# Performance work log

Hardware: AMD Instinct MI355X
Metric: run time of the kernel (lower is better)

## Reference

```python
"""Two layers of a conditioned hybrid decoder trunk (Griffin-style parallel gated merge of
three token mixers + squared-ReLU MLP), run for a prompt group and a sample group that
share the same weights.

Per layer (pre-RMSNorm, adaLN shift/scale/gate from the per-sequence conditioning c):
  h  = RMSNorm(x) * (1 + scale1) + shift1
  z  = h @ w_in  (ONE combined projection; columns split among all mixers + merge gates)
  A: RG-LRU  : causal depthwise conv(width 4, bias) -> block-diagonal r/i gates ->
               h_t = a_t h_{t-1} + sqrt(1-a_t^2) (i_t x_t),  a_t = sigmoid(L)^(8 r_t)
  B: chunk MLP (gMLP spatial gating): u * (tril(W_s) LN(v) + b), chunks of 128 positions,
               16 channel groups each with its own 128x128 position-mixing matrix
  C: short gated conv (LFM2 style): B * conv_w3(C * x_c)
  merged = sum_b sigmoid(g_b) * (y_b @ w_br_b);  x += gate1 * (merged @ w_o)
  x += gate2 * (relu(RMSNorm(x)*(1+scale2)+shift2 @ w_ff1)^2 @ w_ff2)
Final RMSNorm.

Inputs: x_prompt (BATCH, SEQ, D_MODEL), x_sample (DEC_BATCH, DEC_SEQ, D_MODEL),
  c_prompt (BATCH, D_MODEL), c_sample (DEC_BATCH, D_MODEL),
  state_lru_h (DEPTH, DEC_BATCH, W_A), state_lru_conv (DEPTH, DEC_BATCH, 3, W_A),
  state_sconv (DEPTH, DEC_BATCH, 2, W_C), then weights (leading DEPTH axis).
Returns the tuple:
  y_prompt (BATCH, SEQ, D_MODEL), y_sample (DEC_BATCH, DEC_SEQ, D_MODEL),
  new_lru_h_prompt (DEPTH, BATCH, W_A), new_lru_conv_prompt (DEPTH, BATCH, 3, W_A),
  new_sconv_prompt (DEPTH, BATCH, 2, W_C),
  new_lru_h_sample (DEPTH, DEC_BATCH, W_A), new_lru_conv_sample (DEPTH, DEC_BATCH, 3, W_A),
  new_sconv_sample (DEPTH, DEC_BATCH, 2, W_C),
  new_chunk_v_sample (DEPTH, DEC_BATCH, DEC_SEQ, W_B)  (normalised v rows of the new chunk)
"""
import jax, jax.numpy as jnp
from jax import lax
import numpy as np

D_MODEL = 1024
BATCH = 8
SEQ = 2048
DEPTH = 2
DEC_BATCH = 128
DEC_SEQ = 8

W_A = D_MODEL
H_A = 16
HD_A = W_A // H_A
CONV_A = 4
LRU_C = 8.0
W_B = D_MODEL
G_B = 16
GD_B = W_B // G_B
CHUNK = 128
W_C = D_MODEL
CONV_C = 3
D_FF = 4 * D_MODEL
N_MOD = 6
IN_SPLITS = (W_A, W_B, W_B, W_C, W_C, W_C, D_MODEL, D_MODEL, D_MODEL)
IN_COLS = sum(IN_SPLITS)
EPS = 1e-6


def rmsnorm(x, g):
    xf = x.astype(jnp.float32)
    y = xf * lax.rsqrt(jnp.mean(xf * xf, axis=-1, keepdims=True) + EPS)
    return (y * g.astype(jnp.float32)).astype(x.dtype)


def layernorm(x, g, b):
    xf = x.astype(jnp.float32)
    mu = jnp.mean(xf, axis=-1, keepdims=True)
    var = jnp.mean(jnp.square(xf - mu), axis=-1, keepdims=True)
    y = (xf - mu) * lax.rsqrt(var + EPS)
    return (y * g.astype(jnp.float32) + b.astype(jnp.float32)).astype(x.dtype)


def causal_conv(x, prev, w, b=None):
    """Depthwise causal conv. x (B,T,C), prev (B,K-1,C) past inputs, w (K,C).
    y_t = sum_k w[k] * x_{t-(K-1)+k}. Returns y and the last K-1 input rows."""
    K = w.shape[0]
    T = x.shape[1]
    xp = jnp.concatenate([prev.astype(x.dtype), x], axis=1)
    y = xp[:, 0:T] * w[0]
    for k in range(1, K):
        y = y + xp[:, k:k + T] * w[k]
    if b is not None:
        y = y + b
    return y, xp[:, -(K - 1):]


def rg_lru(xc, h0, wa, ba, wx, bx, lam):
    """Real-gated linear recurrent unit over positions. xc (B,T,W), h0 (B,W)."""
    B, T, W = xc.shape
    xh = xc.reshape(B, T, H_A, HD_A)
    gate_r = jax.nn.sigmoid(jnp.einsum('bthi,hij->bthj', xh, wa).reshape(B, T, W) + ba)
    gate_i = jax.nn.sigmoid(jnp.einsum('bthi,hij->bthj', xh, wx).reshape(B, T, W) + bx)
    log_a = -LRU_C * gate_r.astype(jnp.float32) * jax.nn.softplus(-lam.astype(jnp.float32))
    a = jnp.exp(log_a)
    mult = jnp.sqrt(-jnp.expm1(2.0 * log_a))
    bterm = mult * (gate_i * xc).astype(jnp.float32)
    bterm = bterm.at[:, 0].add(a[:, 0] * h0.astype(jnp.float32))

    def combine(left, right):
        al, bl = left
        ar, br = right
        return al * ar, ar * bl + br

    _, hs = lax.associative_scan(combine, (a, bterm), axis=1)
    return hs.astype(xc.dtype), hs[:, -1]


def chunk_mix(v, ws, bs):
    """Causal chunked position mixing. v (B,T,W_B); ws (G_B,CHUNK,CHUNK); bs (G_B,CHUNK).
    Chunks start at positions that are multiples of CHUNK (T counted from a chunk start)."""
    B, T, W = v.shape
    n_chunks = -(-T // CHUNK)
    t_pad = n_chunks * CHUNK
    vp = jnp.pad(v, ((0, 0), (0, t_pad - T), (0, 0)))
    vr = vp.reshape(B, n_chunks, CHUNK, G_B, GD_B)
    mask = jnp.tril(jnp.ones((CHUNK, CHUNK), dtype=bool))
    wm = jnp.where(mask[None], ws, jnp.zeros((), ws.dtype))
    out = jnp.einsum('gts,bnsgc->bntgc', wm, vr) + jnp.transpose(bs)[None, None, :, :, None]
    return out.reshape(B, t_pad, W)[:, :T]


def trunk_layer(x, c, h0, lconv0, sconv0, w_ada, b_ada, g_norm1, g_norm2, w_in,
                lru_conv_w, lru_conv_b, lru_wa, lru_ba, lru_wx, lru_bx, lru_lambda,
                cm_ln_g, cm_ln_b, cm_ws, cm_bs, sc_conv_w,
                w_br_a, w_br_b, w_br_c, w_o, w_ff1, w_ff2):
    mod = jax.nn.silu(c) @ w_ada + b_ada
    shift1, scale1, gate1, shift2, scale2, gate2 = [m[:, None, :] for m in jnp.split(mod, N_MOD, axis=-1)]

    h = rmsnorm(x, g_norm1) * (1.0 + scale1) + shift1
    z = h @ w_in
    idx = np.cumsum(IN_SPLITS)[:-1].tolist()
    xa, u, v, gb, gc, xc, g_a, g_b, g_c = jnp.split(z, idx, axis=-1)

    xa_c, lconv_new = causal_conv(xa, lconv0, lru_conv_w, lru_conv_b)
    ya, h_last = rg_lru(xa_c, h0, lru_wa, lru_ba, lru_wx, lru_bx, lru_lambda)

    vn = layernorm(v, cm_ln_g, cm_ln_b)
    yb = u * chunk_mix(vn, cm_ws, cm_bs)

    q = gc * xc
    qc, sconv_new = causal_conv(q, sconv0, sc_conv_w)
    yc = gb * qc

    merged = (jax.nn.sigmoid(g_a) * (ya @ w_br_a)
              + jax.nn.sigmoid(g_b) * (yb @ w_br_b)
              + jax.nn.sigmoid(g_c) * (yc @ w_br_c))
    x = x + gate1 * (merged @ w_o)

    h2 = rmsnorm(x, g_norm2) * (1.0 + scale2) + shift2
    ff = jnp.square(jax.nn.relu(h2 @ w_ff1)) @ w_ff2
    x = x + gate2 * ff
    return x, h_last, lconv_new, sconv_new, vn


def setup_inputs(seed: int = 0) -> dict:
    key = jax.random.key(seed)
    ks = iter(jax.random.split(key, 40))
    f32 = jnp.float32

    def nrm(shape, scale):
        return jax.random.normal(next(ks), shape, f32) * scale

    a_init = jax.random.uniform(next(ks), (DEPTH, W_A), f32, 0.9, 0.999)
    inp = {
        "x_prompt": nrm((BATCH, SEQ, D_MODEL), 1.0),
        "x_sample": nrm((DEC_BATCH, DEC_SEQ, D_MODEL), 1.0),
        "c_prompt": nrm((BATCH, D_MODEL), 1.0),
        "c_sample": nrm((DEC_BATCH, D_MODEL), 1.0),
        "state_lru_h": nrm((DEPTH, DEC_BATCH, W_A), 0.5),
        "state_lru_conv": nrm((DEPTH, DEC_BATCH, CONV_A - 1, W_A), 1.0),
        "state_sconv": nrm((DEPTH, DEC_BATCH, CONV_C - 1, W_C), 1.0),
        "w_ada": nrm((DEPTH, D_MODEL, N_MOD * D_MODEL), D_MODEL ** -0.5),
        "b_ada": nrm((DEPTH, N_MOD * D_MODEL), 0.01),
        "g_norm1": 1.0 + nrm((DEPTH, D_MODEL), 0.02),
        "g_norm2": 1.0 + nrm((DEPTH, D_MODEL), 0.02),
        "g_final": 1.0 + nrm((D_MODEL,), 0.02),
        "w_in": nrm((DEPTH, D_MODEL, IN_COLS), D_MODEL ** -0.5),
        "lru_conv_w": nrm((DEPTH, CONV_A, W_A), CONV_A ** -0.5),
        "lru_conv_b": nrm((DEPTH, W_A), 0.01),
        "lru_wa": nrm((DEPTH, H_A, HD_A, HD_A), HD_A ** -0.5),
        "lru_ba": nrm((DEPTH, W_A), 0.01),
        "lru_wx": nrm((DEPTH, H_A, HD_A, HD_A), HD_A ** -0.5),
        "lru_bx": nrm((DEPTH, W_A), 0.01),
        "lru_lambda": jnp.log(a_init) - jnp.log1p(-a_init),
        "cm_ln_g": 1.0 + nrm((DEPTH, W_B), 0.02),
        "cm_ln_b": nrm((DEPTH, W_B), 0.01),
        "cm_ws": nrm((DEPTH, G_B, CHUNK, CHUNK), CHUNK ** -0.5),
        "cm_bs": 1.0 + nrm((DEPTH, G_B, CHUNK), 0.01),
        "sc_conv_w": nrm((DEPTH, CONV_C, W_C), CONV_C ** -0.5),
        "w_br_a": nrm((DEPTH, W_A, D_MODEL), W_A ** -0.5),
        "w_br_b": nrm((DEPTH, W_B, D_MODEL), W_B ** -0.5),
        "w_br_c": nrm((DEPTH, W_C, D_MODEL), W_C ** -0.5),
        "w_o": nrm((DEPTH, D_MODEL, D_MODEL), D_MODEL ** -0.5),
        "w_ff1": nrm((DEPTH, D_MODEL, D_FF), D_MODEL ** -0.5),
        "w_ff2": nrm((DEPTH, D_FF, D_MODEL), D_FF ** -0.5),
    }
    return inp


def reference(x_prompt, x_sample, c_prompt, c_sample, state_lru_h, state_lru_conv, state_sconv,
              w_ada, b_ada, g_norm1, g_norm2, g_final, w_in, lru_conv_w, lru_conv_b,
              lru_wa, lru_ba, lru_wx, lru_bx, lru_lambda, cm_ln_g, cm_ln_b, cm_ws, cm_bs,
              sc_conv_w, w_br_a, w_br_b, w_br_c, w_o, w_ff1, w_ff2):
    xp, xs = x_prompt, x_sample
    bp = x_prompt.shape[0]
    hp_l, lcp_l, scp_l = [], [], []
    hs_l, lcs_l, scs_l, vs_l = [], [], [], []
    for l in range(DEPTH):
        weights = (w_ada[l], b_ada[l], g_norm1[l], g_norm2[l], w_in[l],
                   lru_conv_w[l], lru_conv_b[l], lru_wa[l], lru_ba[l], lru_wx[l], lru_bx[l],
                   lru_lambda[l], cm_ln_g[l], cm_ln_b[l], cm_ws[l], cm_bs[l], sc_conv_w[l],
                   w_br_a[l], w_br_b[l], w_br_c[l], w_o[l], w_ff1[l], w_ff2[l])
        h0p = jnp.zeros((bp, W_A), jnp.float32)
        lc0p = jnp.zeros((bp, CONV_A - 1, W_A), xp.dtype)
        sc0p = jnp.zeros((bp, CONV_C - 1, W_C), xp.dtype)
        xp, hp, lcp, scp, _vp = trunk_layer(xp, c_prompt, h0p, lc0p, sc0p, *weights)
        hp_l.append(hp); lcp_l.append(lcp); scp_l.append(scp)
        xs, hs, lcs, scs, vs = trunk_layer(xs, c_sample, state_lru_h[l], state_lru_conv[l],
                                           state_sconv[l], *weights)
        hs_l.append(hs); lcs_l.append(lcs); scs_l.append(scs); vs_l.append(vs)
    y_prompt = rmsnorm(xp, g_final)
    y_sample = rmsnorm(xs, g_final)
    return (y_prompt, y_sample,
            jnp.stack(hp_l), jnp.stack(lcp_l), jnp.stack(scp_l),
            jnp.stack(hs_l), jnp.stack(lcs_l), jnp.stack(scs_l), jnp.stack(vs_l))
```

## Files before the change

kernel.hip:

```cpp
#include <hip/hip_runtime.h>
#include <hip/hip_cooperative_groups.h>
#include <cstdio>
#include <cstdint>
namespace cg = cooperative_groups;

#define LAS __attribute__((address_space(3)))
typedef unsigned short bf16_t;
typedef short bf16x8 __attribute__((ext_vector_type(8)));
typedef float f32x4 __attribute__((ext_vector_type(4)));
typedef float f32x2 __attribute__((ext_vector_type(2)));
typedef unsigned u32x4 __attribute__((ext_vector_type(4)));
typedef unsigned u32x2 __attribute__((ext_vector_type(2)));
typedef int i32x4 __attribute__((ext_vector_type(4)));
typedef int i32x8 __attribute__((ext_vector_type(8)));

constexpr int D = 1024, NBATCH = 136, MH = 8704, MT = 17408, INC = 9216, DFF = 4096;
constexpr float EPS = 1e-6f;
constexpr size_t O_YP = 0, O_HP = 17825792, O_LCP = O_HP + 16384, O_SCP = O_LCP + 49152, O_HS = O_SCP + 32768,
                 O_LCS = O_HS + 262144, O_SCS = O_LCS + 786432, O_VS = O_SCS + 524288;
constexpr size_t WS_WIN = 0;
constexpr size_t WS_WBR = WS_WIN + 2ull * 6144 * 1024 * 2;
constexpr size_t WS_WO3 = WS_WBR + 2ull * 3 * 1024 * 1024 * 2;
constexpr size_t WS_WF1 = WS_WO3 + 2ull * 1024 * 1024 * 2;
constexpr size_t WS_WF2 = WS_WF1 + 2ull * 4096 * 1024 * 2;
// ... 182 lines not shown
#pragma unroll
            for (int m = 0; m < 4; ++m)
#pragma unroll
                for (int n = 0; n < 2; ++n) acc[a][b][m][n] = (f32x4){0.f, 0.f, 0.f, 0.f};
    i32x8 At[4], B0[2], B1[2];
    int f8sc = 0x7C7C7C7C;
    asm volatile("" : "+v"(f8sc));
    const char* cA = (const char*)(g.A + (size_t)cur.g * g.a_gs) + (size_t)cur.pm * 2 * hA + (size_t)cur.k0 * kstep;
    const char* cB = (const char*)(g.Bt + (size_t)cur.g * g.b_gs) + (size_t)cur.pn * 2 * hB + (size_t)cur.k0 * kstep;
    PG8_STAGE(PG8_SB(0, 0), cB, voffB); PG8_STAGE(PG8_SB(0, 1), cB + hB, voffB); PG8_STAGE(PG8_SA(0, 0), cA, voffA); PG8_STAGE(PG8_SA(0, 1), cA + hA, voffA);
    if (wr == 1) PG8_BAR;
    PG8_WAIT_V(2); PG8_BAR;
    PG8_STAGE(PG8_SB(1, 0), cB + kstep, voffB); PG8_STAGE(PG8_SA(1, 0), cA + kstep, voffA); PG8_STAGE(PG8_SB(1, 1), cB + hB + kstep, voffB);
    PG8_WAIT_V(6); PG8_BAR;
    for (;;) {
        const bool has_next = S.next(ui + 1, nxt);
        const char* nA = has_next ? (const char*)(g.A + (size_t)nxt.g * g.a_gs) + (size_t)nxt.pm * 2 * hA + (size_t)nxt.k0 * kstep : cA;
        const char* nB = has_next ? (const char*)(g.Bt + (size_t)nxt.g * g.b_gs) + (size_t)nxt.pn * 2 * hB + (size_t)nxt.k0 * kstep : cB;
        const int nt = cur.nkt;
        for (int t = 0; t < nt; t += 2) {
            const bool last = (t == nt - 2);
            const char* a1 = cA + (size_t)(t + 1) * kstep;
            const char* a2 = last ? nA : cA + (size_t)(t + 2) * kstep; const char* b2 = last ? nB : cB + (size_t)(t + 2) * kstep;
            const char* a3 = a2 + kstep; const char* b3 = b2 + kstep;
            PG8_LDB(B0, 0, 0); PG8_LDB(B1, 0, 1); PG8_SCHED; PG8_LDA(At, 0, 0); PG8_STAGE(PG8_SA(1, 1), a1 + hA, voffA);
            PG8_WAIT_V(8); PG8_WAIT_L(0); PG8_BAR; PG8_MMA(0, 0, At, B0); PG8_MMA(0, 1, At, B1); PG8_BAR; PG8_SCHED;
            PG8_LDA(At, 0, 1); PG8_STAGE(PG8_SB(0, 0), b2, voffB); PG8_STAGE(PG8_SB(0, 1), b2 + hB, voffB); PG8_STAGE(PG8_SA(0, 0), a2, voffA);
            PG8_WAIT_V(8); PG8_WAIT_L(0); PG8_BAR; PG8_MMA(1, 0, At, B0); PG8_MMA(1, 1, At, B1); PG8_BAR; PG8_SCHED;
            PG8_LDB(B0, 1, 0); PG8_LDB(B1, 1, 1); PG8_SCHED; PG8_LDA(At, 1, 0); PG8_STAGE(PG8_SA(0, 1), a2 + hA, voffA);
            PG8_WAIT_V(8); PG8_WAIT_L(0); PG8_BAR; PG8_MMA(0, 0, At, B0); PG8_MMA(0, 1, At, B1); PG8_BAR; PG8_SCHED;
            PG8_LDA(At, 1, 1); PG8_STAGE(PG8_SB(1, 0), b3, voffB); PG8_STAGE(PG8_SB(1, 1), b3 + hB, voffB); PG8_STAGE(PG8_SA(1, 0), a3, voffA);
            PG8_WAIT_V(8); PG8_WAIT_L(0); PG8_BAR; PG8_MMA(1, 0, At, B0); PG8_MMA(1, 1, At, B1); PG8_BAR; PG8_SCHED;
        }
        if (wr == 0) PG8_BAR;
        if constexpr (F8) asm volatile("s_nop 15\n\ts_nop 15" ::: "memory");
        E(acc, cur, wr, wc, fr, fq);
        if (!has_next) break;
#pragma unroll
        for (int a = 0; a < 2; ++a)
#pragma unroll
            for (int b = 0; b < 2; ++b)
#pragma unroll
                for (int m = 0; m < 4; ++m)
#pragma unroll
                    for (int n = 0; n < 2; ++n) acc[a][b][m][n] = (f32x4){0.f, 0.f, 0.f, 0.f};
        cur = nxt; cA = nA; cB = nB; ++ui;
        if (wr == 1) PG8_BAR;
    }
    PG8_WAIT_V(0);
    PG8_BAR;
#undef PG8_SA
#undef PG8_SB
#undef PG8_STAGE
#undef PG8_LDA
#undef PG8_LDB
#undef PG8_MMA
#undef PG8_WAIT_V
#undef PG8_WAIT_L
#undef PG8_BAR
#undef PG8_SCHED
}
}
using pg8::Unit;
typedef f32x4 AccT[2][2][4][2];

#define EPI_FOR_ROWS _Pragma("unroll") for (int ai = 0; ai < 2; ++ai) _Pragma("unroll") for (int m = 0; m < 4; ++m)
#define EPI_R (u.pm * 256 + ai * 128 + wr * 64 + m * 16 + fr)

struct EpiMod {
    float* mod; const float* b_ada;
    __device__ __forceinline__ void operator()(const AccT& acc, const Unit& u, int wr, int wc, int fr, int fq) const {
        EPI_FOR_ROWS { const int r = EPI_R;
            if (r < NBATCH) {
#pragma unroll
                for (int bj = 0; bj < 2; ++bj) {
                    const int c0 = u.pn * 256 + bj * 128 + wc * 32 + 8 * fq;
                    const f32x4 b0 = *(const f32x4*)(b_ada + c0), b1 = *(const f32x4*)(b_ada + c0 + 4);
                    *(f32x4*)(mod + (size_t)r * 12288 + c0) = acc[ai][bj][m][0] + b0; *(f32x4*)(mod + (size_t)r * 12288 + c0 + 4) = acc[ai][bj][m][1] + b1;
                }
            }
        }
    }
};
__device__ __forceinline__ void derive_pass(KP p) {
    const int gt = blockIdx.x * 512 + opaque_tid(), NGT = gridDim.x * 512;
    const float* mod = (const float*)(p->ws + WS_MOD); bf16_t* sha = (bf16_t*)(p->ws + WS_SHA); float* gb = (float*)(p->ws + WS_GB);
    for (int i = gt; i < 2 * 2 * NBATCH * 256; i += NGT) {
        const int k = (i & 255) * 4, r = (i >> 8) % NBATCH, q = (i >> 8) / NBATCH, L = q >> 1, which = q & 1;
        const float* mr = mod + (size_t)r * 12288 + L * 6144 + which * 3072 + k;
        const f32x4 sh = *(const f32x4*)mr, sc = *(const f32x4*)(mr + 1024);
        const f32x4 gn = *(const f32x4*)(p->in[which ? 10 : 9] + L * 1024 + k);
        (void)sh; (void)sha;
        *(f32x4*)(gb + ((size_t)q * NBATCH + r) * 1024 + k) = gn * (sc + 1.f);
    }
}
struct EpiSW {
    float* o; int ld;
    __device__ __forceinline__ void operator()(const AccT& acc, const Unit& u, int wr, int wc, int fr, int fq) const {
        EPI_FOR_ROWS { const int r = EPI_R;
            if (r < NBATCH) {
#pragma unroll
                for (int bj = 0; bj < 2; ++bj) { float* p = o + (size_t)r * ld + u.pn * 256 + bj * 128 + wc * 32 + 8 * fq;
                    *(f32x4*)p = acc[ai][bj][m][0]; *(f32x4*)(p + 4) = acc[ai][bj][m][1]; }
            }}
    }
};
struct EpiG1 {
    bf16_t* Z; const float* rss; const float* sw; int h; float* vs; int pn0;
    __device__ __forceinline__ void operator()(const AccT& acc, const Unit& u, int wr, int wc, int fr, int fq) const {
        const int pn_ = u.pn + pn0;
        const bool gate = pn_ >= 24, vcol = (pn_ >> 2) == 2, fastb = u.pm < 32;
        const int colb = pn_ * 256 + wc * 32 + 8 * fq;
        f32x4 swv[2][2];
        if (fastb) { const float* swr = sw + (size_t)(4 * h + (u.pm >> 3)) * INC + colb;
#pragma unroll
            for (int bj = 0; bj < 2; ++bj) { swv[bj][0] = *(const f32x4*)(swr + bj * 128); swv[bj][1] = *(const f32x4*)(swr + bj * 128 + 4); } }
        EPI_FOR_ROWS { const int r = EPI_R;
            const f32x4 q = *(const f32x4*)(rss + (size_t)r * 16 + 4 * fq);
            float ssum = (q[0] + q[1]) + (q[2] + q[3]); ssum += __shfl_xor(ssum, 16); ssum += __shfl_xor(ssum, 32);
            const float rstd = __builtin_amdgcn_rsqf(ssum * (1.f / 1024.f) + EPS);
            if (!fastb) { const float* swr = sw + (size_t)batch_of(grow_of(r, h)) * INC + colb;
#pragma unroll
                for (int bj = 0; bj < 2; ++bj) { swv[bj][0] = *(const f32x4*)(swr + bj * 128); swv[bj][1] = *(const f32x4*)(swr + bj * 128 + 4); } }
            bf16_t* zr = Z + (size_t)r * INC + colb;
            float ls = 0.f, lq = 0.f;
#pragma unroll
            for (int bj = 0; bj < 2; ++bj) {
                f32x4 v0 = acc[ai][bj][m][0] * rstd + swv[bj][0], v1 = acc[ai][bj][m][1] * rstd + swv[bj][1];
                if (gate) {
#pragma unroll
                    for (int e = 0; e < 4; ++e) { v0[e] = sigm(v0[e]); v1[e] = sigm(v1[e]); } }
                u32x4 w; w.x = pk2(v0[0], v0[1]); w.y = pk2(v0[2], v0[3]); w.z = pk2(v1[0], v1[1]); w.w = pk2(v1[2], v1[3]);
                *(u32x4*)(zr + bj * 128) = w;
                if (vcol) {
#pragma unroll
                    for (int e = 0; e < 4; ++e) { ls += v0[e] + v1[e]; lq += v0[e] * v0[e] + v1[e] * v1[e]; }
                }
            }
            if (vcol) {
                ls += __shfl_xor(ls, 16); ls += __shfl_xor(ls, 32); lq += __shfl_xor(lq, 16); lq += __shfl_xor(lq, 32);
                if (fq == 0) *(f32x2*)(vs + (size_t)r * 32 + ((pn_ & 3) * 4 + wc) * 2) = (f32x2){ls, lq};
            }
        }
    }
};
struct EpiGate {
    bf16_t* Z; const float* rss; const float* sw; int h;
    __device__ __forceinline__ void operator()(const AccT& acc, const Unit& u, int wr, int wc, int fr, int fq) const {
        const int colb = (24 + u.pn) * 256 + wc * 32 + 8 * fq;
        EPI_FOR_ROWS { const int r = EPI_R;
            const f32x4 q = *(const f32x4*)(rss + (size_t)r * 16 + 4 * fq);
            float ssum = (q[0] + q[1]) + (q[2] + q[3]); ssum += __shfl_xor(ssum, 16); ssum += __shfl_xor(ssum, 32);
            const float rstd = __builtin_amdgcn_rsqf(ssum * (1.f / 1024.f) + EPS);
            const float* swr = sw + (size_t)batch_of(grow_of(r, h)) * INC + colb;
            bf16_t* zr = Z + (size_t)r * INC + colb;
#pragma unroll
            for (int bj = 0; bj < 2; ++bj) {
                const f32x4 s0 = *(const f32x4*)(swr + bj * 128), s1 = *(const f32x4*)(swr + bj * 128 + 4);
                f32x4 v0 = acc[ai][bj][m][0] * rstd + s0, v1 = acc[ai][bj][m][1] * rstd + s1;
#pragma unroll
                for (int e = 0; e < 4; ++e) { v0[e] = sigm(v0[e]); v1[e] = sigm(v1[e]); }
                u32x4 w; w.x = pk2(v0[0], v0[1]); w.y = pk2(v0[2], v0[3]); w.z = pk2(v1[0], v1[1]); w.w = pk2(v1[2], v1[3]);
                *(u32x4*)(zr + bj * 128) = w;
            }
        }
    }
};
struct EpiBR {
    bf16_t* Z;
    __device__ __forceinline__ void operator()(const AccT& acc, const Unit& u, int wr, int wc, int fr, int fq) const {
        EPI_FOR_ROWS { const int r = EPI_R;
            bf16_t* gp = Z + (size_t)r * INC + 6144 + u.g * 1024 + u.pn * 256 + wc * 32 + 8 * fq;
#pragma unroll
            for (int bj = 0; bj < 2; ++bj) {
                const u32x4 gw = *(const u32x4*)(gp + bj * 128);
// ... 146 lines not shown
__device__ __forceinline__ void tr_job(const float* W, int K, int N, bf16_t* WT, int ldt, int ncopy, int copy_stride, int gw, int NGW, float* scr, int lane, int ldw = 0) {
    if (ldw == 0) ldw = N;
    const int nblk = N / 32, items = (K / 64) * nblk;
    f32x4 ta[8], tb[8];
    int it = gw; bool ha = it < items;
    if (ha) TR_LOAD(ta, W, ldw, (it / nblk) * 64, (it % nblk) * 32);
    for (;;) {
        const int itb = it + NGW; const bool hb = itb < items;
        if (hb) TR_LOAD(tb, W, ldw, (itb / nblk) * 64, (itb % nblk) * 32);
        if (!ha) break;
        tr_store(ta, WT, ldt, (it / nblk) * 64, (it % nblk) * 32, scr, lane, ncopy, copy_stride);
        it = itb + NGW; ha = it < items;
        if (ha) TR_LOAD(ta, W, ldw, (it / nblk) * 64, (it % nblk) * 32);
        if (!hb) break;
        tr_store(tb, WT, ldt, (itb / nblk) * 64, (itb % nblk) * 32, scr, lane, ncopy, copy_stride);
    }
}
__device__ __forceinline__ void p0_convert(KP p, unsigned char* smem, int part, int wblk, int nblk) {
    const int tid = opaque_tid(), lane = tid & 63, wave = tid >> 6;
    const int gw = wblk * 8 + wave, NGW = nblk * 8;
    float* scr = (float*)(smem + wave * 8448);
    unsigned char* ws = p->ws;
    const int gt = wblk * 512 + tid, NGT = nblk * 512;
    if (part == 0) {
        for (int l = 0; l < 2; ++l) tr_job(p->in[7] + (size_t)l * 1024 * 6144, 1024, 6144, (bf16_t*)(ws + WS_Z) + (size_t)l * 6144 * 1024, 1024, 1, 0, (gw + 832 * l) % NGW, NGW, scr, lane);
        for (int i = gt; i < 256 * 1024 / 8; i += NGT) {
            const int row = i >> 7, k = (i & 127) * 8;
            u32x4 o = {0u, 0u, 0u, 0u};
            if (row < NBATCH) {
                const float* c = row < 8 ? p->in[2] + (size_t)row * 1024 + k : p->in[3] + (size_t)(row - 8) * 1024 + k;
                float f[8];
#pragma unroll
                for (int e = 0; e < 8; ++e) { const float v = c[e]; f[e] = v * sigm(v); }
                o = pack8(f);
            }
            *(u32x4*)((bf16_t*)(ws + WS_CA) + (size_t)row * 1024 + k) = o;
        }
        return;
    }
    for (int l = 0; l < 2; ++l) {
        tr_job(p->in[12] + (size_t)l * 1024 * INC, 1024, 6144, (bf16_t*)(ws + WS_WIN) + (size_t)l * 6144 * 1024, 1024, 1, 0, gw, NGW, scr, lane, INC);
        {
            const float* Wg = p->in[12] + (size_t)l * 1024 * INC + 6144;
            bf16_t* Tb = (bf16_t*)(ws + WS_Z + ZT_GATE) + (size_t)l * 3072 * 1024; unsigned char* T8 = ws + WS_W8 + (size_t)l * 3072 * 1024;
            for (int it = (gw + 700) % NGW; it < 16 * 96; it += NGW) {
                const int k0 = (it / 96) * 64, n0 = (it % 96) * 32;
                f32x4 tv[8];
                TR_LOAD(tv, Wg, INC, k0, n0);
#pragma unroll
                for (int i = 0; i < 8; ++i) { float* d = scr + (8 * i + (lane >> 3)) * 33 + (lane & 7) * 4; d[0] = tv[i][0]; d[1] = tv[i][1]; d[2] = tv[i][2]; d[3] = tv[i][3]; }
                LDS_WAIT();
                { const int c = lane & 7;
#pragma unroll
                  for (int j = 0; j < 4; ++j) { const int n = (lane >> 3) + 8 * j; const float* q = scr + (8 * c) * 33 + n;
                      u32x4 o; o.x = pk2(q[0], q[33]); o.y = pk2(q[66], q[99]); o.z = pk2(q[132], q[165]); o.w = pk2(q[198], q[231]);
                      *(u32x4*)(Tb + (size_t)(n0 + n) * 1024 + k0 + 8 * c) = o; } }
                { const int c = lane & 3;
#pragma unroll
                  for (int j = 0; j < 2; ++j) { const int n = (lane >> 2) + 16 * j; const float* q = scr + (16 * c) * 33 + n;
                      u32x4 o;
                      o.x = pk4_fp8(64.f * q[0], 64.f * q[33], 64.f * q[66], 64.f * q[99]); o.y = pk4_fp8(64.f * q[132], 64.f * q[165], 64.f * q[198], 64.f * q[231]);
                      o.z = pk4_fp8(64.f * q[264], 64.f * q[297], 64.f * q[330], 64.f * q[363]); o.w = pk4_fp8(64.f * q[396], 64.f * q[429], 64.f * q[462], 64.f * q[495]);
                      *(u32x4*)(T8 + (size_t)(n0 + n) * 1024 + k0 + 16 * c) = o; } }
                LDS_WAIT();
            }
        }
        tr_job(p->in[29] + (size_t)l * 1024 * DFF, 1024, DFF, (bf16_t*)(ws + WS_WF1) + (size_t)l * DFF * 1024, 1024, 1, 0, (gw + 1024) % NGW, NGW, scr, lane);
        tr_job(p->in[30] + (size_t)l * DFF * 1024, DFF, 1024, (bf16_t*)(ws + WS_WF2) + (size_t)l * 1024 * DFF, DFF, 1, 0, gw, NGW, scr, lane);
        for (int br = 0; br < 3; ++br)
            tr_job(p->in[25 + br] + (size_t)l * 1024 * 1024, 1024, 1024, (bf16_t*)(ws + WS_WBR) + ((size_t)l * 3 + br) * 1024 * 1024, 1024, 1, 0, (gw + 512 * br) % NGW, NGW, scr, lane);
        tr_job(p->in[28] + (size_t)l * 1024 * 1024, 1024, 1024, (bf16_t*)(ws + WS_WO3) + (size_t)l * 1024 * 1024, 1024, 1, 0, (gw + 1536) % NGW, NGW, scr, lane);
    }
    for (int job = gw; job < 128; job += NGW) {
        const int nb = job & 1, mat = (job >> 1) & 1, lh = job >> 2;
        const float* W = p->in[mat ? 17 : 15] + (size_t)lh * 4096;
        tr_item(W, 64, (bf16_t*)(ws + WS_LRUW) + (size_t)lh * 8192 + mat * 4096, 64, 0, nb * 32, scr, lane, 1, 0);
    }
    for (int i = gt; i < 2 * 16 * 128 * 128 / 8; i += NGT) {
        const f32x4 a = *(const f32x4*)(p->in[22] + (size_t)i * 8), b = *(const f32x4*)(p->in[22] + (size_t)i * 8 + 4);
        u32x4 o; o.x = pk2(a[0], a[1]); o.y = pk2(a[2], a[3]); o.z = pk2(b[0], b[1]); o.w = pk2(b[2], b[3]);
        *(u32x4*)((bf16_t*)(ws + WS_CMW) + (size_t)i * 8) = o;
    }
}
__device__ __forceinline__ void sha_prepare(KP p, int q2) {
    const int tid = opaque_tid();
    const float* mod = (const float*)(p->ws + WS_MOD); bf16_t* sha = (bf16_t*)(p->ws + WS_SHA) + (size_t)q2 * 256 * 1024;
    const int L = q2 >> 1, which = q2 & 1;
    for (int i0 = tid; i0 < NBATCH * 256; i0 += 512 * 4) {
        f32x4 sh[4];
#pragma unroll
        for (int j = 0; j < 4; ++j) { const int i = i0 + 512 * j; if (i < NBATCH * 256) sh[j] = *(const f32x4*)(mod + (size_t)(i >> 8) * 12288 + L * 6144 + which * 3072 + (i & 255) * 4); }
#pragma unroll
        for (int j = 0; j < 4; ++j) { const int i = i0 + 512 * j; if (i < NBATCH * 256) { u32x2 w; w.x = pk2(sh[j][0], sh[j][1]); w.y = pk2(sh[j][2], sh[j][3]); *(u32x2*)(sha + (size_t)(i >> 8) * 1024 + (i & 255) * 4) = w; } }
    }
    asm volatile("s_waitcnt vmcnt(0)" ::: "memory");
    __syncthreads();
}
__device__ __forceinline__ void xg0_pass(KP p, int h) {
    const int tid_ = opaque_tid(), lane = tid_ & 63, gw = blockIdx.x * 8 + (tid_ >> 6), NGW = gridDim.x * 8;
    bf16_t* XG = (bf16_t*)(p->ws + WS_XG); float* rsa = (float*)(p->ws + WS_RSA);
    for (int r = gw; r < MH; r += NGW) {
        const int grow = grow_of(r, h), b = batch_of(grow);
        const float* xr = grow < 16384 ? p->in[0] + (size_t)grow * 1024 : p->in[1] + (size_t)(grow - 16384) * 1024;
        const float* sc1 = (const float*)(p->ws + WS_MOD) + (size_t)b * 12288 + 1024;
        float ss = 0.f;
#pragma unroll
        for (int j = 0; j < 4; ++j) {
            const int c = lane * 4 + 256 * j;
            const f32x4 v = *(const f32x4*)(xr + c), q = *(const f32x4*)(p->in[9] + c) * (*(const f32x4*)(sc1 + c) + 1.f);
            ss += (v[0] * v[0] + v[1] * v[1]) + (v[2] * v[2] + v[3] * v[3]);
            u32x2 w; w.x = pk2(v[0] * q[0], v[1] * q[1]); w.y = pk2(v[2] * q[2], v[3] * q[3]);
            *(u32x2*)(XG + (size_t)r * 1024 + c) = w;
            *(unsigned*)(p->ws + WS_XG8 + (size_t)r * 1024 + c) = pk4_fp8(v[0] * q[0], v[1] * q[1], v[2] * q[2], v[3] * q[3]);
        }
        ss = wave_sum(ss);
        if (lane < 16) rsa[(size_t)r * 16 + lane] = lane == 0 ? ss : 0.f;
    }
}
__device__ __forceinline__ void final_pass(KP p) {
    const int tid_ = opaque_tid(), lane = tid_ & 63, gw = blockIdx.x * 8 + (tid_ >> 6), NGW = gridDim.x * 8;
    const float* rsf = (const float*)(p->ws + WS_RSF); const float* gf = p->in[11];
    f32x4 q[4];
#pragma unroll
    for (int j = 0; j < 4; ++j) q[j] = *(const f32x4*)(gf + lane * 4 + 256 * j);
    for (int g0 = gw; g0 < MT; g0 += 2 * NGW) {
        f32x4 v[2][4]; float rs[2];
#pragma unroll
        for (int r = 0; r < 2; ++r) { const int grow = g0 + r * NGW; if (grow < MT) { rs[r] = sum16(rsf + (size_t)grow * 16);
#pragma unroll
            for (int j = 0; j < 4; ++j) v[r][j] = *(const f32x4*)(p->out + (size_t)grow * 1024 + lane * 4 + 256 * j); } }
#pragma unroll
        for (int r = 0; r < 2; ++r) { const int grow = g0 + r * NGW; if (grow < MT) { const float rstd = __builtin_amdgcn_rsqf(rs[r] * (1.f / 1024.f) + EPS);
#pragma unroll
            for (int j = 0; j < 4; ++j) *(f32x4*)(p->out + (size_t)grow * 1024 + lane * 4 + 256 * j) = v[r][j] * rstd * q[j]; } }
    }
}
__device__ __forceinline__ void sum_pass(KP p) {
    bf16_t* Z = (bf16_t*)(p->ws + WS_Z);
    const int gt = blockIdx.x * 512 + opaque_tid(), NGT = gridDim.x * 512;
    for (int i0 = gt; i0 < MH * 128; i0 += 4 * NGT) {
        u32x4 a[4], b[4], c[4];
#pragma unroll
        for (int j = 0; j < 4; ++j) { const int i = i0 + j * NGT; if (i < MH * 128) { const bf16_t* z = Z + (size_t)(i >> 7) * INC + 6144 + (i & 127) * 8; a[j] = *(const u32x4*)z; b[j] = *(const u32x4*)(z + 1024); c[j] = *(const u32x4*)(z + 2048); } }
#pragma unroll
        for (int j = 0; j < 4; ++j) { const int i = i0 + j * NGT; if (i < MH * 128) {
            float fa[8], fb[8], fc[8]; unpack8(a[j], fa); unpack8(b[j], fb); unpack8(c[j], fc);
#pragma unroll
            for (int e = 0; e < 8; ++e) fa[e] = (fa[e] + fb[e]) + fc[e];
            *(u32x4*)(Z + (size_t)(i >> 7) * INC + 6144 + (i & 127) * 8) = pack8(fa); } }
    }
}
__device__ __forceinline__ void ln_from_partials(const float* vs, float& mean, float& rstd) {
    float s = 0.f, q = 0.f;
#pragma unroll
    for (int i = 0; i < 8; ++i) { const f32x4 v = *(const f32x4*)(vs + 4 * i); s += v[0] + v[2]; q += v[1] + v[3]; }
    mean = s * (1.f / 1024.f);
    const float var = fmaxf(q * (1.f / 1024.f) - mean * mean, 0.f);
    rstd = __builtin_amdgcn_rsqf(var + EPS);
}
__device__ __forceinline__ void mixC_item(KP p, int l, int h, int item) {
    bf16_t* Z = (bf16_t*)(p->ws + WS_Z);
    const int tid = opaque_tid(), ch0 = (tid & 127) * 8, sub = tid >> 7, r0 = item * 32 + sub * 8;
    const bool prompt = r0 < 8192;
    const bool halo = prompt && (r0 & 2047) != 0;
    u32x4 gbw[8], gcw[8], xcw[8], hg[2], hx[2];
#pragma unroll
    for (int i = 0; i < 8; ++i) { const bf16_t* zr = Z + (size_t)(r0 + i) * INC + ch0; gbw[i] = *(const u32x4*)(zr + 3072); gcw[i] = *(const u32x4*)(zr + 4096); xcw[i] = *(const u32x4*)(zr + 5120); }
    float q1[8], q2[8];
    int js = 0;
    if (halo) {
#pragma unroll
        for (int i = 0; i < 2; ++i) { const bf16_t* zr = Z + (size_t)(r0 - 1 - i) * INC + ch0; hg[i] = *(const u32x4*)(zr + 4096); hx[i] = *(const u32x4*)(zr + 5120); }
        float a[8], b[8];
        unpack8(hg[0], a); unpack8(hx[0], b);
#pragma unroll
        for (int e = 0; e < 8; ++e) q1[e] = a[e] * b[e];
        unpack8(hg[1], a); unpack8(hx[1], b);
#pragma unroll
        for (int e = 0; e < 8; ++e) q2[e] = a[e] * b[e];
    } else if (!prompt) {
        js = 64 * h + ((r0 - 8192) >> 3);
        const float* st = p->in[6] + ((size_t)(l * 128 + js) * 2) * 1024 + ch0;
        const f32x4 a0 = *(const f32x4*)st, a1 = *(const f32x4*)(st + 4), b0 = *(const f32x4*)(st + 1024), b1 = *(const f32x4*)(st + 1028);
#pragma unroll
        for (int e = 0; e < 4; ++e) { q2[e] = a0[e]; q2[4 + e] = a1[e]; q1[e] = b0[e]; q1[4 + e] = b1[e]; }
    } else {
#pragma unroll
        for (int e = 0; e < 8; ++e) { q1[e] = 0.f; q2[e] = 0.f; }
    }
    const float* w = p->in[24] + (size_t)l * 3 * 1024 + ch0;
    float w0[8], w1[8], w2[8];
    { const f32x4 a = *(const f32x4*)w, b = *(const f32x4*)(w + 4), c = *(const f32x4*)(w + 1024), d = *(const f32x4*)(w + 1028), e2 = *(const f32x4*)(w + 2048), f = *(const f32x4*)(w + 2052);
// ... 280 lines not shown
#pragma unroll
            for (int j = 0; j < 8; ++j) {
                float hh = h0s[j];
#pragma unroll
                for (int t = 0; t < 8; ++t) { const int row = j * 8 + t; const f32x2 ab = AB[row * 256 + tid]; hh = ab.x * hh + ab.y; AB[row * 256 + tid].x = hh; }
                p->out[O_HS + (size_t)(l * 128 + 64 * h + grp * 8 + j) * 1024 + chs] = hh;
            }
        }
    }
    __syncthreads();
    if (sample) {
#pragma unroll
        for (int i = 0; i < 8; ++i) {
            const int row = wid * 8 + i;
#pragma unroll
            for (int j = 0; j < 2; ++j) {
                const f32x4 v = *(const f32x4*)&AB[row * 256 + (lane + 64 * j) * 2];
                *(unsigned*)(Z + (size_t)(r0 + row) * INC + hb * 256 + (lane + 64 * j) * 2) = pk2(v[0], v[2]);
            }
        }
        __syncthreads();
    }
}

__device__ __forceinline__ void lru_finish(KP p, int l, int h, int idx, unsigned char* smem, int slot) {
    bf16_t* Z = (bf16_t*)(p->ws + WS_Z);
    const int tid = opaque_tid(), lane = tid & 63, wid = tid >> 6;
    const int hb = idx & 3, s = idx >> 7, tt = (idx >> 2) & 31, r0 = s * 2048 + tt * 64;
    unsigned* AP = (unsigned*)(smem + slot * 65536);
    if (tid < 256) {
        const int chs = hb * 256 + tid;
        const float* car = (const float*)(p->ws + WS_CAR);
        f32x2 cr[31];
#pragma unroll
        for (int k = 0; k < 31; ++k) if (k < tt) cr[k] = *(const f32x2*)(car + ((size_t)(s * 32 + k) * 1024 + chs) * 2);
        float hh = 0.f;
#pragma unroll
        for (int k = 0; k < 31; ++k) if (k < tt) hh = cr[k].x * hh + cr[k].y;
#pragma unroll 16
        for (int row = 0; row < 64; ++row) { const unsigned w = AP[row * 256 + tid]; const float a = __builtin_amdgcn_exp2f((float)__builtin_bit_cast(_Float16, (unsigned short)(w & 0xffffu))); hh = a * hh + hi_f(w); AP[row * 256 + tid] = __float_as_uint(hh); }
        if (tt == 31) p->out[O_HP + (size_t)(l * 8 + 4 * h + s) * 1024 + chs] = hh;
    }
    __syncthreads();
#pragma unroll
    for (int i = 0; i < 8; ++i) {
        const int row = wid * 8 + i;
        const f32x4 v = *(const f32x4*)(const void*)&AP[row * 256 + lane * 4];
        u32x2 o; o.x = pk2(v[0], v[1]); o.y = pk2(v[2], v[3]);
        *(u32x2*)(Z + (size_t)(r0 + row) * INC + hb * 256 + lane * 4) = o;
    }
    __syncthreads();
}

#ifndef PHM
#define PHM 0xFFFF
#endif
#ifndef NSYNC
#define NSYNC 1
#endif
#define GSYNC do { FRESH_P; XcdBarrier xb_; xb_.bar = (unsigned*)(p->ws + WS_BAR); xb_.x = xb_xcc_id(); xb_.st = (volatile LAS unsigned*)((LAS unsigned char*)smem + 131072); xcd_barrier(xb_); } while (0)
__global__ void __launch_bounds__(512) mega(Params p_unused) {
    cg::grid_group grid = cg::this_grid();
    extern __shared__ __attribute__((aligned(16))) unsigned char smem[];
    LAS unsigned char* lds = (LAS unsigned char*)smem;
    volatile LAS unsigned* xst = (volatile LAS unsigned*)(lds + 131072);
    if (threadIdx.x == 0) { xst[0] = 0u; xst[1] = 0u; }
    __syncthreads();
    { FRESH_P; (void)xcd_barrier_post((unsigned*)(p->ws + WS_BAR), xst); }

    if (PHM & 1) { FRESH_P; p0_convert(p, smem, 0, blockIdx.x, gridDim.x); }
    { FRESH_P; if (p->ws == nullptr) grid.sync(); }
    GSYNC;
    if (PHM & 3) {
        FRESH_P;
        if (blockIdx.x < 48) {
            unsigned char* ws = p->ws;
            pg8::Gemm g{(const bf16_t*)(ws + WS_CA), (const bf16_t*)(ws + WS_Z), 1024, 1024, 1024, 0, 0};
            pg8::Order S; S.init(1, 48, 1, gridDim.x, blockIdx.x, 16);
            EpiMod E{(float*)(ws + WS_MOD), p->in[8]};
            pg8::gemm_phase(lds, g, S, E);
        } else p0_convert(p, smem, 1, blockIdx.x - 48, gridDim.x - 48);
    }
    GSYNC;
    if (PHM & 4) {
        FRESH_P; unsigned char* ws = p->ws;
        const int G = gridDim.x, bid = blockIdx.x;
        int off = 0;
        for (int q = 0; q < 6; ++q) {
            const int l = q / 3, kind = q % 3, N = kind == 0 ? 6144 : (kind == 1 ? 3072 : DFF);
            const bf16_t* Bt = kind == 0 ? (const bf16_t*)(ws + WS_WIN) + (size_t)l * 6144 * 1024
                             : kind == 1 ? (const bf16_t*)(ws + WS_Z + ZT_GATE) + (size_t)l * 3072 * 1024 : (const bf16_t*)(ws + WS_WF1) + (size_t)l * DFF * 1024;
            pg8::Gemm g{(const bf16_t*)(ws + WS_SHA) + (size_t)(l * 2 + (kind == 2)) * 256 * 1024, Bt, 1024, 1024, 1024, 0, 0};
            pg8::Order S; S.init(1, N / 256, 1, G, (bid - off + G) % G, 16);
            { pg8::Unit u0; if (S.next(0, u0)) sha_prepare(p, l * 2 + (kind == 2)); }
            EpiSW E{kind == 2 ? (float*)(ws + WS_SW2) + (size_t)l * NBATCH * DFF : (float*)(ws + WS_SW1) + (size_t)l * NBATCH * INC + (kind == 1 ? 6144 : 0), kind == 2 ? DFF : INC};
            pg8::gemm_phase(lds, g, S, E);
            off = (off + N / 256) % G;
        }
        derive_pass(p);
        xg0_pass(p, 0);
    }
    GSYNC;

    for (int hl = 0; hl < 4; ++hl) {
        int h = hl >> 1, l = hl & 1;
        asm volatile("" : "+s"(h), "+s"(l));
        if (PHM & 8) {
            FRESH_P; unsigned char* ws = p->ws;
            {
                pg8::Gemm g{(const bf16_t*)(ws + WS_XG), (const bf16_t*)(ws + WS_WIN) + (size_t)l * 6144 * 1024, 1024, 1024, 1024, 0, 0};
                pg8::Order S; S.init(34, 24, 1, gridDim.x, blockIdx.x, 16);
                EpiG1 E{(bf16_t*)(ws + WS_Z), (const float*)(ws + WS_RSA), (const float*)(ws + WS_SW1) + (size_t)l * NBATCH * INC, h, (float*)(ws + WS_VS), 0};
                pg8::gemm_phase(lds, g, S, E);
            }
            {
                pg8::Gemm g{(const bf16_t*)(ws + WS_XG8), (const bf16_t*)(ws + WS_W8) + (size_t)l * 3072 * 512, 512, 512, 512, 0, 0};
                pg8::Order S; S.init(34, 12, 1, (int)gridDim.x - 48, blockIdx.x >= 48 ? (int)blockIdx.x - 48 : (1 << 28), 8);
                EpiGate E{(bf16_t*)(ws + WS_Z), (const float*)(ws + WS_RSA), (const float*)(ws + WS_SW1) + (size_t)l * NBATCH * INC, h};
                pg8::gemm_phase<EpiGate, pg8::Order, true>(lds, g, S, E);
            }
        }
        GSYNC;
        if (PHM & 16) {
            FRESH_P;
            for (int it = blockIdx.x; it < 256 + 16; it += gridDim.x) {
                if (it < 256) mixB_prompt_item(p, l, it, smem);
                else mixB_sample_item(p, l, h, it - 256);
            }
#pragma unroll 1
            for (int slot = 0; slot < 2; ++slot) lru_item(p, l, h, 1, 0, blockIdx.x + 256 * slot, smem, slot);
        }
        GSYNC;
        if (PHM & 32) {
            FRESH_P;
#pragma unroll 1
            for (int slot = 0; slot < 2; ++slot) lru_finish(p, l, h, blockIdx.x + 256 * slot, smem, slot);
            if (blockIdx.x < 32) lru_item(p, l, h, 2, 1, blockIdx.x, smem, 0);
            else for (int it = blockIdx.x - 32; it < 272; it += gridDim.x - 32) mixC_item(p, l, h, it);
        }
        GSYNC;
        if (PHM & 64) {
            FRESH_P; unsigned char* ws = p->ws; bf16_t* Z = (bf16_t*)(ws + WS_Z);
            pg8::Gemm g{Z, (const bf16_t*)(ws + WS_WBR) + (size_t)l * 3 * 1024 * 1024, INC, 1024, 1024, 1024, (size_t)1024 * 1024};
            pg8::Order S; S.init(34, 4, 3, gridDim.x, blockIdx.x, 16);
            EpiBR E{Z};
            pg8::gemm_phase(lds, g, S, E);
        }
        GSYNC;
        if (PHM & 64) { FRESH_P; sum_pass(p); }
        GSYNC;
        if (PHM & 128) {
            FRESH_P; unsigned char* ws = p->ws;
            pg8::Gemm g{(const bf16_t*)(ws + WS_Z) + 6144, (const bf16_t*)(ws + WS_WO3) + (size_t)l * 1024 * 1024, INC, 1024, 1024, 0, 0};
            pg8::Order S; S.init(34, 4, 1, gridDim.x, blockIdx.x, 16);
            EpiRes<false> E{p->in[0], p->in[1], p->out, (const float*)(ws + WS_MOD) + l * 6144 + 2048, (const float*)(ws + WS_GB) + (size_t)(l * 2 + 1) * NBATCH * 1024,
                     (bf16_t*)(ws + WS_XG), (float*)(ws + WS_RSB), h, l == 0, 0, nullptr, nullptr, nullptr, 0};
            pg8::gemm_phase(lds, g, S, E);
        }
        GSYNC;
        if (PHM & 256) {
            FRESH_P; unsigned char* ws = p->ws;
            pg8::Gemm g{(const bf16_t*)(ws + WS_XG), (const bf16_t*)(ws + WS_WF1) + (size_t)l * DFF * 1024, 1024, 1024, 1024, 0, 0};
            pg8::Order S; S.init(32, 16, 1, gridDim.x, blockIdx.x, 16);
            EpiFF1 E{(bf16_t*)(ws + WS_Z), (const float*)(ws + WS_RSB), (const float*)(ws + WS_SW2) + (size_t)l * NBATCH * DFF, h, nullptr};
            pg8::gemm_phase(lds, g, S, E);
        }
        GSYNC;
        if (PHM & 512) {
            FRESH_P; unsigned char* ws = p->ws;
            unsigned* skf = (unsigned*)(ws + WS_BAR + 16384) + (h * 2 + l) * 256;
            unsigned* pdone = (unsigned*)(ws + WS_BAR + 16384 + 8192) + (h * 2 + l) * 64;
            if (blockIdx.x >= 224) {
                const int j = (int)blockIdx.x - 224;
                {
                    pg8::Gemm g{(const bf16_t*)(ws + WS_XG), (const bf16_t*)(ws + WS_WF1) + (size_t)l * DFF * 1024, 1024, 1024, 1024, 0, 0};
                    pg8::OrderOne S1{32 + (j >> 4), j & 15, 16};
                    EpiFF1 E{(bf16_t*)(ws + WS_Z), (const float*)(ws + WS_RSB), (const float*)(ws + WS_SW2) + (size_t)l * NBATCH * DFF, h, pdone + (j >> 4) * 32};
                    pg8::gemm_phase(lds, g, S1, E);
                }
                if (threadIdx.x < 64) {
                    unsigned sp = 0;
                    while (xb_ld(pdone + (j >> 4) * 32) < 16u) { __builtin_amdgcn_s_sleep(2); if (++sp > (1u << 22)) break; }
                    __builtin_amdgcn_fence(__ATOMIC_ACQUIRE, "agent");
                    asm volatile("s_waitcnt vmcnt(0)" ::: "memory");
                }
                __syncthreads();
            }
            pg8::Gemm g{(const bf16_t*)(ws + WS_Z), (const bf16_t*)(ws + WS_WF2) + (size_t)l * 1024 * DFF, DFF, DFF, DFF, 0, 0};
            pg8::OrderSK S; S.c = blockIdx.x;
            EpiRes<true> E{nullptr, nullptr, p->out, (const float*)(ws + WS_MOD) + l * 6144 + 5120, l == 0 ? (const float*)(ws + WS_GB) + (size_t)2 * NBATCH * 1024 : nullptr,
                     (bf16_t*)(ws + WS_XG), l == 0 ? (float*)(ws + WS_RSA) : (float*)(ws + WS_RSF), h, 0, l == 1, ws + WS_XG8,
                     (float*)(ws + WS_Z + (72ull << 20)), skf, (int)blockIdx.x};
            pg8::gemm_phase(lds, g, S, E);
            if (h == 0 && l == 1) xg0_pass(p, 1);
        }
        GSYNC;
    }
    if (PHM & 1024) { FRESH_P; final_pass(p); }
}

extern "C" void kernel_launch(void* const* d_in, const int* in_sizes, int n_in, void* d_out, int out_size, void* d_ws, size_t ws_size, hipStream_t stream) {
    static int grid_blocks = 0;
    if (grid_blocks == 0) {
        if (n_in != 31 || ws_size < WS_END) { fprintf(stderr, "kernel_launch: need 31 inputs and %zu bytes of workspace, got %d / %zu\n", (size_t)WS_END, n_in, ws_size); grid_blocks = -1; return; }
        int dev = 0, cus = 0, per_cu = 0;
        hipGetDevice(&dev);
        hipDeviceGetAttribute(&cus, hipDeviceAttributeMultiprocessorCount, dev);
        hipFuncSetAttribute((const void*)mega, hipFuncAttributeMaxDynamicSharedMemorySize, LDS_BYTES);
        hipOccupancyMaxActiveBlocksPerMultiprocessor(&per_cu, (const void*)mega, 512, LDS_BYTES);
        if (per_cu < 1) { fprintf(stderr, "kernel_launch: occupancy query says %d blocks per CU\n", per_cu); per_cu = 1; }
        if (per_cu > 1) per_cu = 1;
        grid_blocks = cus * per_cu;
        if (grid_blocks != 256) { fprintf(stderr, "kernel_launch: built for a 256-CU device, got %d\n", grid_blocks); if (grid_blocks > 256) grid_blocks = 256; else { grid_blocks = -1; return; } }
    }
    if (grid_blocks < 0) return;
    Params p{};
    for (int i = 0; i < 31; ++i) p.in[i] = (const float*)d_in[i];
    p.out = (float*)d_out; p.ws = (unsigned char*)d_ws;
    if (hipMemsetAsync((unsigned char*)d_ws + WS_BAR, 0, 32768, stream) != hipSuccess) { fprintf(stderr, "kernel_launch: memset of the barrier words failed\n"); return; }
    void* args[] = {&p};
    hipError_t e = hipLaunchCooperativeKernel((const void*)mega, dim3(grid_blocks), dim3(512), args, LDS_BYTES, stream);
    if (e != hipSuccess) fprintf(stderr, "cooperative launch failed: %s (grid %d)\n", hipGetErrorString(e), grid_blocks);
}
```

Baseline: 2.606 ms.

## Hoist derive pass before shift GEMMs and restrict xg0 passes to idle blocks

```diff
diff --git a/kernel.hip b/kernel.hip
--- a/kernel.hip
+++ b/kernel.hip
@@ -288,15 +288,16 @@
         }
     }
 };
-__device__ __forceinline__ void derive_pass(KP p) {
-    const int gt = blockIdx.x * 512 + opaque_tid(), NGT = gridDim.x * 512;
+__device__ __forceinline__ void derive_pass(KP p, int wblk, int nblk) {
+    const int gt = wblk * 512 + opaque_tid(), NGT = nblk * 512;
     const float* mod = (const float*)(p->ws + WS_MOD); bf16_t* sha = (bf16_t*)(p->ws + WS_SHA); float* gb = (float*)(p->ws + WS_GB);
     for (int i = gt; i < 2 * 2 * NBATCH * 256; i += NGT) {
         const int k = (i & 255) * 4, r = (i >> 8) % NBATCH, q = (i >> 8) / NBATCH, L = q >> 1, which = q & 1;
         const float* mr = mod + (size_t)r * 12288 + L * 6144 + which * 3072 + k;
         const f32x4 sh = *(const f32x4*)mr, sc = *(const f32x4*)(mr + 1024);
         const f32x4 gn = *(const f32x4*)(p->in[which ? 10 : 9] + L * 1024 + k);
-        (void)sh; (void)sha;
+        u32x2 w; w.x = pk2(sh[0], sh[1]); w.y = pk2(sh[2], sh[3]);
+        *(u32x2*)(sha + ((size_t)q * 256 + r) * 1024 + k) = w;
         *(f32x4*)(gb + ((size_t)q * NBATCH + r) * 1024 + k) = gn * (sc + 1.f);
     }
 }
@@ -609,32 +610,19 @@
         *(u32x4*)((bf16_t*)(ws + WS_CMW) + (size_t)i * 8) = o;
     }
 }
-__device__ __forceinline__ void sha_prepare(KP p, int q2) {
-    const int tid = opaque_tid();
-    const float* mod = (const float*)(p->ws + WS_MOD); bf16_t* sha = (bf16_t*)(p->ws + WS_SHA) + (size_t)q2 * 256 * 1024;
-    const int L = q2 >> 1, which = q2 & 1;
-    for (int i0 = tid; i0 < NBATCH * 256; i0 += 512 * 4) {
-        f32x4 sh[4];
-#pragma unroll
-        for (int j = 0; j < 4; ++j) { const int i = i0 + 512 * j; if (i < NBATCH * 256) sh[j] = *(const f32x4*)(mod + (size_t)(i >> 8) * 12288 + L * 6144 + which * 3072 + (i & 255) * 4); }
-#pragma unroll
-        for (int j = 0; j < 4; ++j) { const int i = i0 + 512 * j; if (i < NBATCH * 256) { u32x2 w; w.x = pk2(sh[j][0], sh[j][1]); w.y = pk2(sh[j][2], sh[j][3]); *(u32x2*)(sha + (size_t)(i >> 8) * 1024 + (i & 255) * 4) = w; } }
-    }
-    asm volatile("s_waitcnt vmcnt(0)" ::: "memory");
-    __syncthreads();
-}
-__device__ __forceinline__ void xg0_pass(KP p, int h) {
-    const int tid_ = opaque_tid(), lane = tid_ & 63, gw = blockIdx.x * 8 + (tid_ >> 6), NGW = gridDim.x * 8;
+__device__ __forceinline__ void xg0_pass(KP p, int h, int wblk, int nblk) {
+    const int tid_ = opaque_tid(), lane = tid_ & 63, gw = wblk * 8 + (tid_ >> 6), NGW = nblk * 8;
+    const float* G1 = (const float*)(p->ws + WS_GB);
     bf16_t* XG = (bf16_t*)(p->ws + WS_XG); float* rsa = (float*)(p->ws + WS_RSA);
     for (int r = gw; r < MH; r += NGW) {
         const int grow = grow_of(r, h), b = batch_of(grow);
         const float* xr = grow < 16384 ? p->in[0] + (size_t)grow * 1024 : p->in[1] + (size_t)(grow - 16384) * 1024;
-        const float* sc1 = (const float*)(p->ws + WS_MOD) + (size_t)b * 12288 + 1024;
+        const float* g = G1 + (size_t)b * 1024;
         float ss = 0.f;
 #pragma unroll
         for (int j = 0; j < 4; ++j) {
             const int c = lane * 4 + 256 * j;
-            const f32x4 v = *(const f32x4*)(xr + c), q = *(const f32x4*)(p->in[9] + c) * (*(const f32x4*)(sc1 + c) + 1.f);
+            const f32x4 v = *(const f32x4*)(xr + c), q = *(const f32x4*)(g + c);
             ss += (v[0] * v[0] + v[1] * v[1]) + (v[2] * v[2] + v[3] * v[3]);
             u32x2 w; w.x = pk2(v[0] * q[0], v[1] * q[1]); w.y = pk2(v[2] * q[2], v[3] * q[3]);
             *(u32x2*)(XG + (size_t)r * 1024 + c) = w;
@@ -1081,6 +1069,8 @@
         } else p0_convert(p, smem, 1, blockIdx.x - 48, gridDim.x - 48);
     }
     GSYNC;
+    if (PHM & 2) { FRESH_P; derive_pass(p, blockIdx.x, gridDim.x); }
+    GSYNC;
     if (PHM & 4) {
         FRESH_P; unsigned char* ws = p->ws;
         const int G = gridDim.x, bid = blockIdx.x;
@@ -1091,13 +1081,11 @@
                              : kind == 1 ? (const bf16_t*)(ws + WS_Z + ZT_GATE) + (size_t)l * 3072 * 1024 : (const bf16_t*)(ws + WS_WF1) + (size_t)l * DFF * 1024;
             pg8::Gemm g{(const bf16_t*)(ws + WS_SHA) + (size_t)(l * 2 + (kind == 2)) * 256 * 1024, Bt, 1024, 1024, 1024, 0, 0};
             pg8::Order S; S.init(1, N / 256, 1, G, (bid - off + G) % G, 16);
-            { pg8::Unit u0; if (S.next(0, u0)) sha_prepare(p, l * 2 + (kind == 2)); }
             EpiSW E{kind == 2 ? (float*)(ws + WS_SW2) + (size_t)l * NBATCH * DFF : (float*)(ws + WS_SW1) + (size_t)l * NBATCH * INC + (kind == 1 ? 6144 : 0), kind == 2 ? DFF : INC};
             pg8::gemm_phase(lds, g, S, E);
             off = (off + N / 256) % G;
         }
-        derive_pass(p);
-        xg0_pass(p, 0);
+        if (bid >= 104) xg0_pass(p, 0, bid - 104, G - 104);
     }
     GSYNC;
 
@@ -1191,7 +1179,7 @@
                      (bf16_t*)(ws + WS_XG), l == 0 ? (float*)(ws + WS_RSA) : (float*)(ws + WS_RSF), h, 0, l == 1, ws + WS_XG8,
                      (float*)(ws + WS_Z + (72ull << 20)), skf, (int)blockIdx.x};
             pg8::gemm_phase(lds, g, S, E);
-            if (h == 0 && l == 1) xg0_pass(p, 1);
+            if (h == 0 && l == 1 && blockIdx.x < 224) xg0_pass(p, 1, blockIdx.x, 224);
         }
         GSYNC;
     }
```

Result: no change. 2.580 ms (-1.0%).
